# Performance work log

Hardware: AMD Instinct MI355X
Metric: run time of the kernel (lower is better)

The kernel has to match this reference:

```python
import jax, jax.numpy as jnp
from jax import lax
import numpy as np

D_MODEL = 1024
BATCH = 16
SEQ = 2048
DEPTH = 1

N_MOD = 6
NORM_EPS = 1e-6
RWKV_HEAD_DIM = 64
RWKV_HEADS = D_MODEL // RWKV_HEAD_DIM
RWKV_WIDTH = RWKV_HEADS * RWKV_HEAD_DIM
DECAY_LORA = 64
A_LORA = 64
GATE_LORA = 128
RWKV_GN_EPS = 64e-5
RWKV_COLS = 3 * RWKV_WIDTH + DECAY_LORA + A_LORA + GATE_LORA
ATTN_GROUPS = ((128, 1), (512, 4), (2048, 16))
N_GROUPS = len(ATTN_GROUPS)
HEADS_PER_GROUP = 4
ATTN_HEAD_DIM = 64
ATTN_WIDTH = N_GROUPS * HEADS_PER_GROUP * ATTN_HEAD_DIM
ATTN_OUT_WIDTH = HEADS_PER_GROUP * ATTN_HEAD_DIM
ROPE_DIM = ATTN_HEAD_DIM // 4
ROPE_THETA = 500000.0
IN_SPLITS = (RWKV_COLS, ATTN_WIDTH, ATTN_WIDTH, ATTN_WIDTH, D_MODEL, D_MODEL)
IN_COLS = sum(IN_SPLITS)
PEER_HEADS = 8
PEER_N_KEYS = 128
PEER_N_EXPERTS = PEER_N_KEYS * PEER_N_KEYS
PEER_QUERY_DIM = 256
PEER_HALF = PEER_QUERY_DIM // 2
PEER_TOPK = 16
PEER_CHUNK = 128


def _split(z, sizes):
    offs = np.cumsum(sizes)[:-1].tolist()
    return jnp.split(z, offs, axis=-1)


def rmsnorm(x, g):
    xf = x.astype(jnp.float32)
    y = xf * lax.rsqrt(jnp.mean(xf * xf, axis=-1, keepdims=True) + NORM_EPS)
    return (y * g.astype(jnp.float32)).astype(x.dtype)


def modulate(n, shift, scale):
    return n * (1 + scale[:, None, :]) + shift[:, None, :]


def partial_rope(x, pos):
    half = ROPE_DIM // 2
    inv = ROPE_THETA ** (-jnp.arange(half, dtype=jnp.float32) / half)
    ang = pos.astype(jnp.float32)[:, None] * inv[None, :]
    bshape = (pos.shape[0],) + (1,) * (x.ndim - 3) + (half,)
    cos, sin = jnp.cos(ang).reshape(bshape), jnp.sin(ang).reshape(bshape)
    xf = x.astype(jnp.float32)
    x1, x2, xp = xf[..., :half], xf[..., half:ROPE_DIM], xf[..., ROPE_DIM:]
    out = jnp.concatenate([x1 * cos - x2 * sin, x2 * cos + x1 * sin, xp], axis=-1)
    return out.astype(x.dtype)


def wkv7_scan(r, w, k, v, a, b):
    B, S, H, N = r.shape
    xs = tuple(t.astype(jnp.float32).transpose(1, 0, 2, 3) for t in (r, w, k, v, a, b))

    def step(state, inp):
        r_t, w_t, k_t, v_t, a_t, b_t = inp
        sa = jnp.einsum('bhij,bhj->bhi', state, a_t)
        state = (state * w_t[:, :, None, :] + sa[..., None] * b_t[:, :, None, :]
                 + v_t[..., None] * k_t[:, :, None, :])
        return state, jnp.einsum('bhij,bhj->bhi', state, r_t)

    init = jnp.zeros((B, H, N, N), jnp.float32)
    _, ys = lax.scan(step, init, xs)
    return ys.transpose(1, 0, 2, 3)


def rwkv7_time_mix(z, rwkv_mu, w0, w2, a0, a2, g2, k_k, k_a, r_k, lnx_g, lnx_b):
    B, S, _ = z.shape
    H, N = RWKV_HEADS, RWKV_HEAD_DIM
    z_prev = jnp.pad(z, ((0, 0), (1, 0), (0, 0)))[:, :-1]
    z = z + (z_prev - z) * rwkv_mu
    r, k, v, wl, al, gl = _split(z, (RWKV_WIDTH, RWKV_WIDTH, RWKV_WIDTH, DECAY_LORA, A_LORA, GATE_LORA))
    w = -jax.nn.softplus(-(w0 + jnp.tanh(wl) @ w2)) - 0.5
    decay = jnp.exp(-jnp.exp(w.astype(jnp.float32)))
    a = jax.nn.sigmoid(a0 + al @ a2)
    g = jax.nn.sigmoid(gl) @ g2
    hv = lambda t: t.reshape(B, S, H, N)
    kk = hv(k * k_k).astype(jnp.float32)
    kk = kk / jnp.maximum(jnp.linalg.norm(kk, axis=-1, keepdims=True), 1e-12)
    k = k * (1 + (a - 1) * k_a)
    r_h, k_h, v_h, a_h = hv(r), hv(k), hv(v), hv(a)
    y = wkv7_scan(r_h, hv(decay), k_h, v_h, -kk, kk * a_h)
    mu = jnp.mean(y, axis=-1, keepdims=True)
    var = jnp.mean(jnp.square(y - mu), axis=-1, keepdims=True)
    y = (y - mu) * lax.rsqrt(var + RWKV_GN_EPS) * lnx_g.reshape(H, N) + lnx_b.reshape(H, N)
    y = y + jnp.sum(r_h * k_h * r_k, axis=-1, keepdims=True) * v_h
    return y.reshape(B, S, RWKV_WIDTH).astype(z.dtype) * g


def dilated_group_attention(q, k, v, window, dilation):
    B, S, H, hd = q.shape
    L = S // dilation
    blk = window // dilation
    nb = -(-L // blk)
    Lp = nb * blk

    def to_sub(t):
        t = t.reshape(B, L, dilation, H, hd).transpose(0, 2, 3, 1, 4)
        t = jnp.pad(t, ((0, 0), (0, 0), (0, 0), (0, Lp - L), (0, 0)))
        return t.reshape(B, dilation, H, nb, blk, hd).astype(jnp.float32)

    qb, kb, vb = to_sub(q), to_sub(k), to_sub(v)

    def band(t):
        prev = jnp.pad(t, ((0, 0), (0, 0), (0, 0), (1, 0), (0, 0), (0, 0)))[:, :, :, :-1]
        return jnp.concatenate([prev, t], axis=-2)

    kk, vv = band(kb), band(vb)
    s = jnp.einsum('bdhnqe,bdhnke->bdhnqk', qb, kk) * (hd ** -0.5)
    qi = jnp.arange(blk)[:, None]
    kj = jnp.arange(2 * blk)[None, :]
    dist = blk + qi - kj
    band_mask = (dist >= 0) & (dist <= blk)
    mask = band_mask[None] & ((jnp.arange(nb)[:, None, None] > 0) | (kj[None] >= blk))
    s = jnp.where(mask, s, -jnp.inf)
    lse = jax.nn.logsumexp(s, axis=-1)
    p = jnp.exp(s - lse[..., None])
    o = jnp.einsum('bdhnqk,bdhnke->bdhnqe', p, vv)
    o = o.reshape(B, dilation, H, Lp, hd)[:, :, :, :L].transpose(0, 3, 1, 2, 4).reshape(B, S, H, hd)
    lse = lse.reshape(B, dilation, H, Lp)[..., :L].transpose(0, 3, 1, 2).reshape(B, S, H)
    return o, lse


def dilated_attention(zq, zk, zv, q_norm_g, k_norm_g, pos):
    B, S, _ = zq.shape
    shp = (B, S, N_GROUPS, HEADS_PER_GROUP, ATTN_HEAD_DIM)
    q = partial_rope(rmsnorm(zq.reshape(shp), q_norm_g[:, None, :]), pos)
    k = partial_rope(rmsnorm(zk.reshape(shp), k_norm_g[:, None, :]), pos)
    v = zv.reshape(shp)
    outs, lses = [], []
    for gi, (win, dil) in enumerate(ATTN_GROUPS):
        o, l = dilated_group_attention(q[:, :, gi], k[:, :, gi], v[:, :, gi], win, dil)
        outs.append(o)
        lses.append(l)
    wts = jax.nn.softmax(jnp.stack(lses), axis=0)
    y = jnp.sum(wts[..., None] * jnp.stack(outs), axis=0)
    return y.reshape(B, S, ATTN_OUT_WIDTH).astype(zq.dtype)


def peer(u, peer_wq, peer_k1, peer_k2, peer_u, peer_v):
    B, S, D = u.shape
    q = (u @ peer_wq).reshape(B, S, PEER_HEADS, PEER_QUERY_DIM).astype(jnp.float32)
    s1 = jnp.einsum('bshe,ne->bshn', q[..., :PEER_HALF], peer_k1.astype(jnp.float32))
    s2 = jnp.einsum('bshe,ne->bshn', q[..., PEER_HALF:], peer_k2.astype(jnp.float32))
    v1, i1 = lax.top_k(s1, PEER_TOPK)
    v2, i2 = lax.top_k(s2, PEER_TOPK)
    cshape = (B, S, PEER_HEADS, PEER_TOPK * PEER_TOPK)
    cand = (v1[..., :, None] + v2[..., None, :]).reshape(cshape)
    cidx = (i1[..., :, None] * PEER_N_KEYS + i2[..., None, :]).reshape(cshape)
    top, sel = lax.top_k(cand, PEER_TOPK)
    idx = jnp.take_along_axis(cidx, sel, axis=-1)
    gate = jax.nn.softmax(top, axis=-1)
    n_chunks = (B * S) // PEER_CHUNK
    hk = PEER_HEADS * PEER_TOPK
    u_c = u.reshape(n_chunks, PEER_CHUNK, D)
    i_c = idx.reshape(n_chunks, PEER_CHUNK, hk)
    g_c = gate.reshape(n_chunks, PEER_CHUNK, hk)

    def chunk(args):
        uc, ic, gc = args
        ue = jnp.take(peer_u, ic, axis=0)
        act = jax.nn.gelu(jnp.einsum('cd,ced->ce', uc, ue).astype(jnp.float32), approximate=False)
        ve = jnp.take(peer_v, ic, axis=0)
        return jnp.einsum('ce,ced->cd', (gc * act).astype(ve.dtype), ve)

    out = lax.map(chunk, (u_c, i_c, g_c))
    return out.reshape(B, S, D).astype(u.dtype)


def _layer(x, c, pos, w_ada, b_ada, norm1_g, w_in, rwkv_mu, w0, w2, a0, a2, g2, k_k, k_a, r_k,
           lnx_g, lnx_b, q_norm_g, k_norm_g, w_br_rwkv, w_br_attn, w_out, norm2_g,
           peer_wq, peer_k1, peer_k2, peer_u, peer_v):
    mod = jax.nn.silu(c) @ w_ada + b_ada
    sh1, sc1, gt1, sh2, sc2, gt2 = jnp.split(mod, N_MOD, axis=-1)
    n1 = modulate(rmsnorm(x, norm1_g), sh1, sc1)
    z = n1 @ w_in
    z_rwkv, zq, zk, zv, z_gr, z_ga = _split(z, IN_SPLITS)
    y_r = rwkv7_time_mix(z_rwkv, rwkv_mu, w0, w2, a0, a2, g2, k_k, k_a, r_k, lnx_g, lnx_b)
    y_a = dilated_attention(zq, zk, zv, q_norm_g, k_norm_g, pos)
    merged = jax.nn.sigmoid(z_gr) * (y_r @ w_br_rwkv) + jax.nn.sigmoid(z_ga) * (y_a @ w_br_attn)
    h = x + gt1[:, None, :] * (merged @ w_out)
    n2 = modulate(rmsnorm(h, norm2_g), sh2, sc2)
    return h + gt2[:, None, :] * peer(n2, peer_wq, peer_k1, peer_k2, peer_u, peer_v)


def setup_inputs(seed: int = 0) -> dict:
    key = jax.random.key(seed)
    ks = iter(jax.random.split(key, 32))
    f32 = jnp.float32
    D, L = D_MODEL, DEPTH

    def nrm(shape, scale):
        return jax.random.normal(next(ks), shape, f32) * scale

    return {
        'x': nrm((BATCH, SEQ, D), 1.0),
        'c': nrm((BATCH, D), 1.0),
        'w_ada': nrm((L, D, N_MOD * D), 0.2 * D ** -0.5),
        'b_ada': nrm((L, N_MOD * D), 0.02),
        'norm1_g': 1.0 + nrm((L, D), 0.05),
        'w_in': nrm((L, D, IN_COLS), D ** -0.5),
        'rwkv_mu': jax.random.uniform(next(ks), (L, RWKV_COLS), f32, 0.05, 0.95),
        'w0': nrm((L, RWKV_WIDTH), 0.5) - 1.0,
        'w2': nrm((L, DECAY_LORA, RWKV_WIDTH), 0.5 * DECAY_LORA ** -0.5),
        'a0': nrm((L, RWKV_WIDTH), 0.3),
        'a2': nrm((L, A_LORA, RWKV_WIDTH), A_LORA ** -0.5),
        'g2': nrm((L, GATE_LORA, RWKV_WIDTH), GATE_LORA ** -0.5),
        'k_k': 0.85 + nrm((L, RWKV_WIDTH), 0.05),
        'k_a': 1.0 + nrm((L, RWKV_WIDTH), 0.05),
        'r_k': nrm((L, RWKV_HEADS, RWKV_HEAD_DIM), 0.1),
        'lnx_g': 1.0 + nrm((L, RWKV_WIDTH), 0.05),
        'lnx_b': nrm((L, RWKV_WIDTH), 0.02),
        'q_norm_g': 1.0 + nrm((L, N_GROUPS, ATTN_HEAD_DIM), 0.05),
        'k_norm_g': 1.0 + nrm((L, N_GROUPS, ATTN_HEAD_DIM), 0.05),
        'w_br_rwkv': nrm((L, RWKV_WIDTH, D), RWKV_WIDTH ** -0.5),
        'w_br_attn': nrm((L, ATTN_OUT_WIDTH, D), ATTN_OUT_WIDTH ** -0.5),
        'w_out': nrm((L, D, D), D ** -0.5),
        'norm2_g': 1.0 + nrm((L, D), 0.05),
        'peer_wq': nrm((L, D, PEER_HEADS * PEER_QUERY_DIM), D ** -0.5),
        'peer_k1': nrm((L, PEER_N_KEYS, PEER_HALF), PEER_HALF ** -0.5),
        'peer_k2': nrm((L, PEER_N_KEYS, PEER_HALF), PEER_HALF ** -0.5),
        'peer_u': nrm((L, PEER_N_EXPERTS, D), D ** -0.5),
        'peer_v': nrm((L, PEER_N_EXPERTS, D), PEER_HEADS ** -0.5),
    }


def reference(x, c, w_ada, b_ada, norm1_g, w_in, rwkv_mu, w0, w2, a0, a2, g2, k_k, k_a, r_k,
              lnx_g, lnx_b, q_norm_g, k_norm_g, w_br_rwkv, w_br_attn, w_out, norm2_g,
              peer_wq, peer_k1, peer_k2, peer_u, peer_v):
    pos = jnp.arange(x.shape[1], dtype=jnp.int32)
    h = x
    for l in range(DEPTH):
        h = _layer(h, c, pos, w_ada[l], b_ada[l], norm1_g[l], w_in[l], rwkv_mu[l], w0[l], w2[l],
# ... rest of the reference not shown
```

## Files before the change

kernel.hip:

```cpp
#include <hip/hip_runtime.h>
#include <hip/hip_cooperative_groups.h>
#include <cstdio>
#include <cstdint>
namespace cg = cooperative_groups;

#ifndef MULTI
#define MULTI 0
#endif
#ifndef DUP
#define DUP -1
#endif

typedef unsigned short u16;
using bf16x8 = __attribute__((ext_vector_type(8))) short;
using bf16x4 = __attribute__((ext_vector_type(4))) short;
using f32x4  = __attribute__((ext_vector_type(4))) float;
using u32x4  = __attribute__((ext_vector_type(4))) unsigned int;
using f32x2  = __attribute__((ext_vector_type(2))) float;

#define DEVINL __device__ __forceinline__

constexpr int T = 32768;
constexpr int SMEM_BYTES = 79872;

// ... 549 lines not shown
    const size_t tok = it / 96;
    const int rem = (int)(it - tok * 96);
    const int hd = rem >> 2, qd = rem & 3;
    const int isk = hd >= 12;
    const int grp = (isk ? hd - 12 : hd) >> 2;
    u16* ptr = p.z_attn + tok * 2304 + hd * 64 + qd * 16;
    uint4 a = *(const uint4*)ptr, c = *(const uint4*)(ptr + 8);
    const uint32_t wv[8] = {a.x, a.y, a.z, a.w, c.x, c.y, c.z, c.w};
    float xv[16];
#pragma unroll
    for (int i = 0; i < 8; ++i) { xv[2 * i] = bflo(wv[i]); xv[2 * i + 1] = bfhi(wv[i]); }
    float ss = 0.f;
#pragma unroll
    for (int i = 0; i < 16; ++i) ss += xv[i] * xv[i];
    ss = quad_sum(ss);
    float rstd = rsqrtf(ss * (1.f / 64.f) + 1e-6f);
    if (!isk) rstd *= 0.125f;
    const float* gp = (isk ? p.kng : p.qng) + grp * 64 + qd * 16;
#pragma unroll
    for (int i = 0; i < 16; ++i) xv[i] = xv[i] * rstd * gp[i];
    if (qd == 0) {
      const float fp = (float)(tok & 2047);
#pragma unroll
      for (int i = 0; i < 8; ++i) {
        float ang = fp * inv_f[i];
        float n = rintf(ang * 0.15915494309189535f);
        float rr = fmaf(-n, 6.2831854820251465f, ang);
        rr = fmaf(-n, -1.7484555e-7f, rr);
        float cs = __cosf(rr), sn = __sinf(rr);
        float x1 = xv[i], x2 = xv[i + 8];
        xv[i] = x1 * cs - x2 * sn;
        xv[i + 8] = x2 * cs + x1 * sn;
      }
    }
    uint32_t o[8];
#pragma unroll
    for (int i = 0; i < 8; ++i) o[i] = pack2(xv[2 * i], xv[2 * i + 1]);
    *(uint4*)ptr = make_uint4(o[0], o[1], o[2], o[3]);
    *(uint4*)(ptr + 8) = make_uint4(o[4], o[5], o[6], o[7]);
  }
}

constexpr int TC = 16;
struct ScanLds {
  float w[TC][64], k[TC][64], a[TC][64], b[TC][64], r[TC][64], v[TC][64], y[TC][64];
  float bonus[TC];
  u16 g[TC][64];
  float cst[8][64];
  float mul[256];
  u16 xw[TC][72], xa[TC][72], xg[TC][136];
  u16 w2s[64][72], a2s[64][72], g2s[64][136];
};
static_assert(sizeof(ScanLds) <= 79872, "scan lds");

DEVINL void rwkv_scan_unit(const Params& p, const u16* X, int unit, char* smem) {
  ScanLds& L = *(ScanLds*)smem;
  const int tid = threadIdx.x, lane = tid & 63, wid = tid >> 6;
  const int b = unit >> 4, h = unit & 15;
  const int fr = lane & 15, fq = lane >> 4;
  const int pt = tid >> 4, pc = (tid & 15) * 4;
  const int rp = tid >> 3, cq = tid & 7;

  __syncthreads();
  {
    const float* srcs[8] = {p.mu + h * 64, p.mu + 1024 + h * 64, p.mu + 2048 + h * 64, p.k_k + h * 64,
                            p.k_a + h * 64, p.r_k + h * 64, p.lnx_g + h * 64, p.lnx_b + h * 64};
#pragma unroll
    for (int i = 0; i < 8; ++i)
      if (tid < 64) L.cst[i][tid] = srcs[i][tid];
    L.mul[tid] = p.mu[3072 + tid];
    const int c = tid >> 2, qq = tid & 3;
    const u16* w2p = p.w2t + (size_t)(h * 64 + c) * 64 + qq * 16;
    const u16* a2p = p.a2t + (size_t)(h * 64 + c) * 64 + qq * 16;
    const u16* g2p = p.g2t + (size_t)(h * 64 + c) * 128 + qq * 32;
    *(u32x4*)&L.w2s[c][qq * 16] = *(const u32x4*)w2p;
    *(u32x4*)&L.w2s[c][qq * 16 + 8] = *(const u32x4*)(w2p + 8);
    *(u32x4*)&L.a2s[c][qq * 16] = *(const u32x4*)a2p;
    *(u32x4*)&L.a2s[c][qq * 16 + 8] = *(const u32x4*)(a2p + 8);
#pragma unroll
    for (int i = 0; i < 4; ++i) *(u32x4*)&L.g2s[c][qq * 32 + i * 8] = *(const u32x4*)(g2p + i * 8);
  }
  const int chn = h * 64 + wid * 16 + fr;
  const float w0c = p.w0[chn], a0c = p.a0[chn];
  const int ec = h * 64 + pc;
  const int lc = (tid & 15) * 16;

  f32x2 S2[2][4];
#pragma unroll
  for (int r_ = 0; r_ < 2; ++r_)
#pragma unroll
    for (int j = 0; j < 4; ++j) S2[r_][j] = (f32x2){0.f, 0.f};

  const size_t tok0 = (size_t)b * 2048;
  uint2 pr0, pr1, pk0, pk1, pv0, pv1;
  uint4 pl0, pl1;
#define PREFETCH(t0_)                                                                                    \
  {                                                                                                      \
    const int t_ = (t0_) + pt;                                                                           \
    const u16* zr_ = p.z_rkv + (tok0 + t_) * 3072 + ec;                                                  \
    pr0 = *(const uint2*)(zr_); pk0 = *(const uint2*)(zr_ + 1024); pv0 = *(const uint2*)(zr_ + 2048);    \
    const u16* xl_ = X + (tok0 + t_) * 256 + lc;                                                         \
    pl0 = *(const uint4*)(xl_); pl1 = *(const uint4*)(xl_ + 8);                                          \
    if (t_ > 0) {                                                                                        \
      pr1 = *(const uint2*)(zr_ - 3072); pk1 = *(const uint2*)(zr_ - 3072 + 1024);                       \
      pv1 = *(const uint2*)(zr_ - 3072 + 2048);                                                          \
    } else {                                                                                             \
      pr1 = make_uint2(0, 0); pk1 = make_uint2(0, 0); pv1 = make_uint2(0, 0);                            \
    }                                                                                                    \
  }
  __syncthreads();
  PREFETCH(0)

  for (int t0 = 0; t0 < 2048; t0 += TC) {
    float r4[4], k4[4], v4[4];
    {
      const float4 mu_r = *(const float4*)&L.cst[0][pc], mu_k = *(const float4*)&L.cst[1][pc], mu_v = *(const float4*)&L.cst[2][pc];
      float c, q;
      c = bflo(pr0.x); q = bflo(pr1.x); r4[0] = c + (q - c) * mu_r.x;
      c = bfhi(pr0.x); q = bfhi(pr1.x); r4[1] = c + (q - c) * mu_r.y;
      c = bflo(pr0.y); q = bflo(pr1.y); r4[2] = c + (q - c) * mu_r.z;
      c = bfhi(pr0.y); q = bfhi(pr1.y); r4[3] = c + (q - c) * mu_r.w;
      c = bflo(pk0.x); q = bflo(pk1.x); k4[0] = c + (q - c) * mu_k.x;
      c = bfhi(pk0.x); q = bfhi(pk1.x); k4[1] = c + (q - c) * mu_k.y;
      c = bflo(pk0.y); q = bflo(pk1.y); k4[2] = c + (q - c) * mu_k.z;
      c = bfhi(pk0.y); q = bfhi(pk1.y); k4[3] = c + (q - c) * mu_k.w;
      c = bflo(pv0.x); q = bflo(pv1.x); v4[0] = c + (q - c) * mu_v.x;
      c = bfhi(pv0.x); q = bfhi(pv1.x); v4[1] = c + (q - c) * mu_v.y;
      c = bflo(pv0.y); q = bflo(pv1.y); v4[2] = c + (q - c) * mu_v.z;
      c = bfhi(pv0.y); q = bfhi(pv1.y); v4[3] = c + (q - c) * mu_v.w;
    }
    *(float4*)&L.r[pt][pc] = make_float4(r4[0], r4[1], r4[2], r4[3]);
    *(float4*)&L.v[pt][pc] = make_float4(v4[0], v4[1], v4[2], v4[3]);
    {
      u16* dstp = (lc < 64) ? &L.xw[pt][lc] : (lc < 128) ? &L.xa[pt][lc - 64] : &L.xg[pt][lc - 128];
      *(uint4*)dstp = pl0;
      *(uint4*)(dstp + 8) = pl1;
    }
    __syncthreads();
    {
      f32x4 cw = {0.f, 0.f, 0.f, 0.f}, ca = {0.f, 0.f, 0.f, 0.f}, cg_ = {0.f, 0.f, 0.f, 0.f};
#pragma unroll
      for (int ks = 0; ks < 2; ++ks) {
        bf16x8 xa_ = *(const bf16x8*)&L.xw[fr][ks * 32 + fq * 8];
        cw = __builtin_amdgcn_mfma_f32_16x16x32_bf16(xa_, *(const bf16x8*)&L.w2s[wid * 16 + fr][ks * 32 + fq * 8], cw, 0, 0, 0);
        bf16x8 xb_ = *(const bf16x8*)&L.xa[fr][ks * 32 + fq * 8];
        ca = __builtin_amdgcn_mfma_f32_16x16x32_bf16(xb_, *(const bf16x8*)&L.a2s[wid * 16 + fr][ks * 32 + fq * 8], ca, 0, 0, 0);
      }
#pragma unroll
      for (int ks = 0; ks < 4; ++ks) {
        bf16x8 xc_ = *(const bf16x8*)&L.xg[fr][ks * 32 + fq * 8];
        cg_ = __builtin_amdgcn_mfma_f32_16x16x32_bf16(xc_, *(const bf16x8*)&L.g2s[wid * 16 + fr][ks * 32 + fq * 8], cg_, 0, 0, 0);
      }
      const int ch = wid * 16 + fr;
      float cum[4];
      cum[0] = __expf(-0.6065306597126334f * sigm(w0c + cw[0]));
#pragma unroll
      for (int j = 1; j < 4; ++j) cum[j] = cum[j - 1] * __expf(-0.6065306597126334f * sigm(w0c + cw[j]));
      {
        const float t0_ = __shfl(cum[3], fr), t1_ = __shfl(cum[3], fr + 16), t2_ = __shfl(cum[3], fr + 32);
        const float pre_ = (fq == 0) ? 1.f : (fq == 1) ? t0_ : (fq == 2) ? t0_ * t1_ : t0_ * t1_ * t2_;
#pragma unroll
        for (int j = 0; j < 4; ++j) cum[j] *= pre_;
      }
#pragma unroll
      for (int j = 0; j < 4; ++j) {
        int tk = fq * 4 + j;
        L.w[tk][ch] = cum[j];
        L.y[tk][ch] = sigm(a0c + ca[j]);
        L.g[tk][ch] = f2bf(cg_[j]);
      }
    }
    __syncthreads();
    {
      float4 al4 = *(const float4*)&L.y[pt][pc];
      const float4 kk_c = *(const float4*)&L.cst[3][pc], ka_c = *(const float4*)&L.cst[4][pc], rk_c = *(const float4*)&L.cst[5][pc];
      float kk0 = k4[0] * kk_c.x, kk1 = k4[1] * kk_c.y, kk2 = k4[2] * kk_c.z, kk3 = k4[3] * kk_c.w;
      float ss = row16_sum(kk0 * kk0 + kk1 * kk1 + kk2 * kk2 + kk3 * kk3);
      float inv = 1.f / fmaxf(sqrtf(ss), 1e-12f);
      kk0 *= inv; kk1 *= inv; kk2 *= inv; kk3 *= inv;
      const float4 wi = *(const float4*)&L.w[pt][pc];
      float4 we = make_float4(1.f, 1.f, 1.f, 1.f);
      if (pt > 0) we = *(const float4*)&L.w[pt - 1][pc];
      const float ri0 = 1.f / wi.x, ri1 = 1.f / wi.y, ri2 = 1.f / wi.z, ri3 = 1.f / wi.w;
      *(float4*)&L.a[pt][pc] = make_float4(-kk0 * we.x, -kk1 * we.y, -kk2 * we.z, -kk3 * we.w);
      *(float4*)&L.b[pt][pc] = make_float4(kk0 * al4.x * ri0, kk1 * al4.y * ri1, kk2 * al4.z * ri2, kk3 * al4.w * ri3);
      *(float4*)&L.r[pt][pc] = make_float4(r4[0] * wi.x, r4[1] * wi.y, r4[2] * wi.z, r4[3] * wi.w);
      float km0 = k4[0] * (1.f + (al4.x - 1.f) * ka_c.x);
      float km1 = k4[1] * (1.f + (al4.y - 1.f) * ka_c.y);
      float km2 = k4[2] * (1.f + (al4.z - 1.f) * ka_c.z);
      float km3 = k4[3] * (1.f + (al4.w - 1.f) * ka_c.w);
      *(float4*)&L.k[pt][pc] = make_float4(km0 * ri0, km1 * ri1, km2 * ri2, km3 * ri3);
      float bs = row16_sum(r4[0] * km0 * rk_c.x + r4[1] * km1 * rk_c.y + r4[2] * km2 * rk_c.z + r4[3] * km3 * rk_c.w);
      if ((tid & 15) == 0) L.bonus[pt] = bs;
    }
    if (t0 + TC < 2048) PREFETCH(t0 + TC)
    __syncthreads();
    {
#define LDVEC(dst, arr, t)                                         \
  {                                                                \
    const f32x4* p4_ = (const f32x4*)&L.arr[t][cq * 8];            \
    f32x4 v0_ = p4_[0], v1_ = p4_[1];                              \
    dst[0] = (f32x2){v0_[0], v0_[1]}; dst[1] = (f32x2){v0_[2], v0_[3]}; \
    dst[2] = (f32x2){v1_[0], v1_[1]}; dst[3] = (f32x2){v1_[2], v1_[3]}; \
  }
      f32x2 cA[4];
      LDVEC(cA, a, 0)
      f32x2 cv = *(const f32x2*)&L.v[0][rp * 2];
#pragma unroll 2
      for (int t = 0; t < TC; ++t) {
        f32x2 nA[4], cB[4], cK[4], cR[4];
        const int tn = (t + 1 < TC) ? t + 1 : t;
        LDVEC(cB, b, t) LDVEC(cK, k, t)
        LDVEC(nA, a, tn)
        const f32x2 nv = *(const f32x2*)&L.v[tn][rp * 2];
        LDVEC(cR, r, t)
        f32x2 p0 = S2[0][0] * cA[0], p1 = S2[0][1] * cA[1], q0 = S2[1][0] * cA[0], q1 = S2[1][1] * cA[1];
        p0 = S2[0][2] * cA[2] + p0; p1 = S2[0][3] * cA[3] + p1; q0 = S2[1][2] * cA[2] + q0; q1 = S2[1][3] * cA[3] + q1;
        p0 = p0 + p1; q0 = q0 + q1;
        const float sa0 = oct_sum(p0[0] + p0[1]);
        const float sa1 = oct_sum(q0[0] + q0[1]);
        const f32x2 sav0 = {sa0, sa0}, sav1 = {sa1, sa1}, vv0 = {cv[0], cv[0]}, vv1 = {cv[1], cv[1]};
#pragma unroll
        for (int j = 0; j < 4; ++j) {
          S2[0][j] = sav0 * cB[j] + (vv0 * cK[j] + S2[0][j]);
          S2[1][j] = sav1 * cB[j] + (vv1 * cK[j] + S2[1][j]);
        }
        f32x2 y0 = S2[0][0] * cR[0], y1 = S2[0][1] * cR[1], z0 = S2[1][0] * cR[0], z1 = S2[1][1] * cR[1];
        y0 = S2[0][2] * cR[2] + y0; y1 = S2[0][3] * cR[3] + y1; z0 = S2[1][2] * cR[2] + z0; z1 = S2[1][3] * cR[3] + z1;
        y0 = y0 + y1; z0 = z0 + z1;
        const float ya = oct_sum(y0[0] + y0[1]);
        const float yb = oct_sum(z0[0] + z0[1]);
        if (cq == 0) *(f32x2*)&L.y[t][rp * 2] = (f32x2){ya, yb};
#pragma unroll
        for (int j = 0; j < 4; ++j) cA[j] = nA[j];
        cv = nv;
      }
      {
        f32x2 wl[4];
        LDVEC(wl, w, TC - 1)
#pragma unroll
        for (int j = 0; j < 4; ++j) { S2[0][j] = S2[0][j] * wl[j]; S2[1][j] = S2[1][j] * wl[j]; }
      }
#undef LDVEC
    }
    __syncthreads();
    {
      const float4 lg_c = *(const float4*)&L.cst[6][pc], lb_c = *(const float4*)&L.cst[7][pc];
      float4 y4 = *(const float4*)&L.y[pt][pc];
      float4 g4;
      {
        uint2 gq = *(const uint2*)&L.g[pt][pc];
        g4 = make_float4(bflo(gq.x), bfhi(gq.x), bflo(gq.y), bfhi(gq.y));
      }
      float4 vv = *(const float4*)&L.v[pt][pc];
      float bs = L.bonus[pt];
      float mean = row16_sum(y4.x + y4.y + y4.z + y4.w) * (1.f / 64.f);
      float d0 = y4.x - mean, d1 = y4.y - mean, d2 = y4.z - mean, d3 = y4.w - mean;
      float var = row16_sum(d0 * d0 + d1 * d1 + d2 * d2 + d3 * d3) * (1.f / 64.f);
      float rs = rsqrtf(var + 64e-5f);
      float o0 = (d0 * rs * lg_c.x + lb_c.x + bs * vv.x) * g4.x;
      float o1 = (d1 * rs * lg_c.y + lb_c.y + bs * vv.y) * g4.y;
      float o2 = (d2 * rs * lg_c.z + lb_c.z + bs * vv.z) * g4.z;
      float o3 = (d3 * rs * lg_c.w + lb_c.w + bs * vv.w) * g4.w;
      uint2 o; o.x = pack2(o0, o1); o.y = pack2(o2, o3);
      *(uint2*)(p.bufB + (tok0 + t0 + pt) * 1024 + ec) = o;
    }
    __syncthreads();
  }
}

struct AttnLds {
  u16 q[64][72];
  u16 k[192][72];
  u16 vt[64][200];
};

DEVINL void attn_unit(const Params& p, int u, char* smem) {
  AttnLds& L = *(AttnLds*)smem;
  const int tid = threadIdx.x, lane = tid & 63, wid = tid >> 6;
  const int fr = lane & 15, fq = lane >> 4;
  const int g = u >> 11;
  int rem = u & 2047;
  const int b = rem >> 7; rem &= 127;
  const int hh = rem >> 5;
  const int w = rem & 31;
  const int dsh = g * 2;
  const int d = 1 << dsh;
  const int nqb = 32 >> dsh;
  const int r = w / nqb, qb = w % nqb;
  const int l0 = qb * 64;
  const int kl0 = l0 - 128;
  const int gh = g * 4 + hh;
  const size_t tokb = (size_t)b * 2048;
  const int rowi = tid >> 2, qd = tid & 3;

  __syncthreads();
#pragma unroll 1
  for (int pass = 0; pass < 7; ++pass) {
    int kind = (pass == 0) ? 0 : (pass < 4 ? 1 : 2);
    int lrow = (pass == 0) ? rowi : (pass < 4 ? (pass - 1) * 64 + rowi : (pass - 4) * 64 + rowi);
    int sub = (kind == 0) ? (l0 + lrow) : (kl0 + lrow);
    bool valid = sub >= 0;
    int pos = sub * d + r;
    float xv[16];
    if (valid) {
      const u16* src = p.z_attn + (tokb + pos) * 2304 + kind * 768 + gh * 64 + qd * 16;
      uint4 a = *(const uint4*)src, c = *(const uint4*)(src + 8);
      uint32_t wv[8] = {a.x, a.y, a.z, a.w, c.x, c.y, c.z, c.w};
#pragma unroll
      for (int i = 0; i < 8; ++i) { xv[2 * i] = bflo(wv[i]); xv[2 * i + 1] = bfhi(wv[i]); }
    } else {
#pragma unroll
      for (int i = 0; i < 16; ++i) xv[i] = 0.f;
    }
    if (kind < 2) {
      uint32_t o[8];
#pragma unroll
      for (int i = 0; i < 8; ++i) o[i] = pack2(xv[2 * i], xv[2 * i + 1]);
      u16* dst = (kind == 0) ? &L.q[lrow][qd * 16] : &L.k[lrow][qd * 16];
      *(uint4*)dst = make_uint4(o[0], o[1], o[2], o[3]);
      *(uint4*)(dst + 8) = make_uint4(o[4], o[5], o[6], o[7]);
    } else {
#pragma unroll
      for (int i = 0; i < 16; ++i) L.vt[qd * 16 + i][lrow] = f2bf(xv[i]);
    }
  }
  __syncthreads();
  bf16x8 qf[2];
#pragma unroll
  for (int ks = 0; ks < 2; ++ks) qf[ks] = *(const bf16x8*)&L.q[wid * 16 + fr][ks * 32 + fq * 8];
  f32x4 sc[9];
#pragma unroll
  for (int i = 0; i < 9; ++i) {
    int kt = wid + i;
    f32x4 a = {0.f, 0.f, 0.f, 0.f};
#pragma unroll
    for (int ks = 0; ks < 2; ++ks) {
      bf16x8 kf = *(const bf16x8*)&L.k[kt * 16 + fr][ks * 32 + fq * 8];
      a = __builtin_amdgcn_mfma_f32_16x16x32_bf16(kf, qf[ks], a, 0, 0, 0);
    }
    sc[i] = a;
  }
  const int ql = wid * 16 + fr;
  float mx = -1e30f;
#pragma unroll
  for (int i = 0; i < 9; ++i)
#pragma unroll
    for (int j = 0; j < 4; ++j) {
      int kl = (wid + i) * 16 + fq * 4 + j;
      bool ok = (kl >= ql) && (kl <= ql + 128) && (kl0 + kl >= 0);
      float s = ok ? sc[i][j] : -1e30f;
      sc[i][j] = s;
      mx = fmaxf(mx, s);
    }
  mx = fmaxf(mx, __shfl_xor(mx, 16));
  mx = fmaxf(mx, __shfl_xor(mx, 32));
  float lsum = 0.f;
  bf16x4 pf[9];
#pragma unroll
  for (int i = 0; i < 9; ++i) {
    float e0 = __expf(sc[i][0] - mx), e1 = __expf(sc[i][1] - mx), e2 = __expf(sc[i][2] - mx), e3 = __expf(sc[i][3] - mx);
    lsum += (e0 + e1) + (e2 + e3);
    pf[i][0] = (short)f2bf(e0); pf[i][1] = (short)f2bf(e1); pf[i][2] = (short)f2bf(e2); pf[i][3] = (short)f2bf(e3);
  }
  lsum += __shfl_xor(lsum, 16);
  lsum += __shfl_xor(lsum, 32);
  f32x4 oacc[4];
#pragma unroll
  for (int db = 0; db < 4; ++db) oacc[db] = (f32x4){0.f, 0.f, 0.f, 0.f};
#pragma unroll
  for (int i = 0; i < 9; ++i) {
    int kt = wid + i;
#pragma unroll
    for (int db = 0; db < 4; ++db) {
      bf16x4 vf = *(const bf16x4*)&L.vt[db * 16 + fr][kt * 16 + fq * 4];
      oacc[db] = __builtin_amdgcn_mfma_f32_16x16x16bf16_1k(vf, pf[i], oacc[db], 0, 0, 0);
    }
  }
  const float invl = 1.f / lsum;
  const int posq = (l0 + ql) * d + r;
  u16* od = p.z_attn + (tokb + posq) * 2304 + gh * 64;
#pragma unroll
  for (int db = 0; db < 4; ++db) {
    uint2 o;
    o.x = pack2(oacc[db][0] * invl, oacc[db][1] * invl);
    o.y = pack2(oacc[db][2] * invl, oacc[db][3] * invl);
    *(uint2*)(od + db * 16 + fq * 4) = o;
  }
  if (fq == 0) p.lse[((size_t)g * T + tokb + posq) * 4 + hh] = mx + __logf(lsum);
}

DEVINL void attn_merge(const Params& p) {
  u16* ya = p.z_lora;
  const size_t n = (size_t)T * 32;
// ... 71 lines not shown
  const int nblk = gridDim.x >> 1, bidx = blockIdx.x >> 1;
  u16(*sK)[136] = (u16(*)[136])smem;
  float* sS = (float*)(smem + 128 * 136 * 2);
  __syncthreads();
  {
    const u16* kb = role ? p.k2b : p.k1b;
    for (int c = tid; c < 128 * 16; c += 256) {
      const int r = c >> 4, ch = c & 15;
      *(u32x4*)&sK[r][ch * 8] = *(const u32x4*)(kb + r * 128 + ch * 8);
    }
  }
  __syncthreads();
  float* lvr = lv + (size_t)role * T * 128;
  int* lir = li + (size_t)role * T * 128;
  for (int unit = bidx; unit < 4096; unit += nblk) {
    const int tok0 = (unit >> 1) * 16, hsel = unit & 1;
    const int head = hsel * 4 + wid;
    bf16x8 af[4];
#pragma unroll
    for (int ks = 0; ks < 4; ++ks)
      af[ks] = *(const bf16x8*)(qp + (size_t)(tok0 + fr) * 2048 + head * 256 + role * 128 + ks * 32 + fq * 8);
    __syncthreads();
#pragma unroll
    for (int nt = 0; nt < 8; ++nt) {
      f32x4 a = {0.f, 0.f, 0.f, 0.f};
#pragma unroll
      for (int ks = 0; ks < 4; ++ks) {
        bf16x8 bfg = *(const bf16x8*)&sK[nt * 16 + fr][ks * 32 + fq * 8];
        a = __builtin_amdgcn_mfma_f32_16x16x32_bf16(af[ks], bfg, a, 0, 0, 0);
      }
      const int key = nt * 16 + fr;
#pragma unroll
      for (int j = 0; j < 4; ++j) sS[(wid * 16 + fq * 4 + j) * RS + (key >> 5) * 33 + (key & 31)] = a[j];
    }
    __syncthreads();
    const int inst = tid >> 2, part = tid & 3;
    const float* row = sS + inst * RS;
    uint32_t top[16], grp[16];
#pragma unroll
    for (int i = 0; i < 16; ++i) {
      top[i] = (sortable(row[part * 33 + i]) & 0xFFFFFF80u) | (uint32_t)(127 - (part * 32 + i));
      grp[i] = (sortable(row[part * 33 + 16 + i]) & 0xFFFFFF80u) | (uint32_t)(127 - (part * 32 + 16 + i));
    }
    bitonic_sort_desc16(top);
    bitonic_sort_desc16(grp);
#pragma unroll
    for (int i = 0; i < 16; ++i) top[i] = max(top[i], grp[15 - i]);
    bitonic_merge_desc16(top);
#pragma unroll
    for (int i = 0; i < 16; ++i) grp[i] = dpp_u<0xB1>(top[i]);
#pragma unroll
    for (int i = 0; i < 16; ++i) top[i] = max(top[i], grp[15 - i]);
    bitonic_merge_desc16(top);
#pragma unroll
    for (int i = 0; i < 16; ++i) grp[i] = dpp_u<0x4E>(top[i]);
#pragma unroll
    for (int i = 0; i < 16; ++i) top[i] = max(top[i], grp[15 - i]);
    bitonic_merge_desc16(top);
    if (part == 0) {
      const int tk = inst & 15, hl = inst >> 4;
      const size_t ob = ((size_t)(tok0 + tk) * 8 + hsel * 4 + hl) * 16;
#pragma unroll
      for (int q4 = 0; q4 < 4; ++q4) {
        const int k0 = 127 - (int)(top[q4 * 4] & 127u), k1 = 127 - (int)(top[q4 * 4 + 1] & 127u);
        const int k2 = 127 - (int)(top[q4 * 4 + 2] & 127u), k3 = 127 - (int)(top[q4 * 4 + 3] & 127u);
        *(float4*)(lvr + ob + q4 * 4) = make_float4(row[(k0 >> 5) * 33 + (k0 & 31)], row[(k1 >> 5) * 33 + (k1 & 31)],
                                                    row[(k2 >> 5) * 33 + (k2 & 31)], row[(k3 >> 5) * 33 + (k3 & 31)]);
        *(int4*)(lir + ob + q4 * 4) = make_int4(k0, k1, k2, k3);
      }
    }
  }
}

DEVINL void peer_route_b(const float* lv, const int* li, int* idx_out, float* gate_out) {
  const float* lv1 = lv; const float* lv2 = lv + (size_t)T * 128;
  const int* li1 = li; const int* li2 = li + (size_t)T * 128;
  for (size_t it = (size_t)blockIdx.x * 256 + threadIdx.x; it < (size_t)T * 8; it += (size_t)gridDim.x * 256) {
    const size_t ob = it * 16;
    float v1[16], v2[16];
#pragma unroll
    for (int q = 0; q < 4; ++q) {
      float4 a = *(const float4*)(lv1 + ob + q * 4), b = *(const float4*)(lv2 + ob + q * 4);
      v1[q * 4] = a.x; v1[q * 4 + 1] = a.y; v1[q * 4 + 2] = a.z; v1[q * 4 + 3] = a.w;
      v2[q * 4] = b.x; v2[q * 4 + 1] = b.y; v2[q * 4 + 2] = b.z; v2[q * 4 + 3] = b.w;
    }
    uint32_t top[16];
#pragma unroll
    for (int j = 0; j < 16; ++j) top[j] = 0u;
#pragma unroll
    for (int i = 0; i < 16; ++i)
#pragma unroll
      for (int j = 0; j < 16; ++j)
        if ((i + 1) * (j + 1) <= 16) {
          uint32_t key = (sortable(v1[i] + v2[j]) & 0xFFFFFF00u) | (uint32_t)(255 - (i * 16 + j));
#pragma unroll
          for (int s_ = 0; s_ < 16; ++s_) {
            uint32_t hi = max(top[s_], key);
            key = min(top[s_], key);
            top[s_] = hi;
          }
        }
    float val[16];
    int eid[16];
    float mx = -1e30f;
#pragma unroll
    for (int s_ = 0; s_ < 16; ++s_) {
      const int cidx = 255 - (int)(top[s_] & 255u);
      const int i = cidx >> 4, j = cidx & 15;
      val[s_] = lv1[ob + i] + lv2[ob + j];
      eid[s_] = li1[ob + i] * 128 + li2[ob + j];
      mx = fmaxf(mx, val[s_]);
    }
    float sum = 0.f;
#pragma unroll
    for (int s_ = 0; s_ < 16; ++s_) { val[s_] = __expf(val[s_] - mx); sum += val[s_]; }
    const float inv = 1.f / sum;
#pragma unroll
    for (int s4 = 0; s4 < 4; ++s4) {
      *(int4*)(idx_out + ob + s4 * 4) = make_int4(eid[s4 * 4], eid[s4 * 4 + 1], eid[s4 * 4 + 2], eid[s4 * 4 + 3]);
      *(float4*)(gate_out + ob + s4 * 4) = make_float4(val[s4 * 4] * inv, val[s4 * 4 + 1] * inv, val[s4 * 4 + 2] * inv, val[s4 * 4 + 3] * inv);
    }
  }
}

DEVINL void dec16(const uint2& w, f32x2 (&d)[8]) {
  d[0] = __builtin_amdgcn_cvt_scalef32_pk_f32_fp4(w.x, 1.0f, 0);
  d[1] = __builtin_amdgcn_cvt_scalef32_pk_f32_fp4(w.x, 1.0f, 1);
  d[2] = __builtin_amdgcn_cvt_scalef32_pk_f32_fp4(w.x, 1.0f, 2);
  d[3] = __builtin_amdgcn_cvt_scalef32_pk_f32_fp4(w.x, 1.0f, 3);
  d[4] = __builtin_amdgcn_cvt_scalef32_pk_f32_fp4(w.y, 1.0f, 0);
  d[5] = __builtin_amdgcn_cvt_scalef32_pk_f32_fp4(w.y, 1.0f, 1);
  d[6] = __builtin_amdgcn_cvt_scalef32_pk_f32_fp4(w.y, 1.0f, 2);
  d[7] = __builtin_amdgcn_cvt_scalef32_pk_f32_fp4(w.y, 1.0f, 3);
}

DEVINL void peer_gather(const Params& p, const u16* n2, const int* idx, const float* gate, u16* dry = nullptr) {
  const int lane = threadIdx.x & 63, wid = threadIdx.x >> 6;
  const int nw = gridDim.x * 4;
  const unsigned char* ub4 = (const unsigned char*)p.ub;
  const unsigned char* vb4 = (const unsigned char*)p.vb;
  for (int tok = blockIdx.x * 4 + wid; tok < T; tok += nw) {
    f32x2 xn[8], acc2[8];
    {
      const uint4* np = (const uint4*)(n2 + (size_t)tok * 1024 + lane * 16);
      uint4 a = np[0], c = np[1];
      uint32_t wv[8] = {a.x, a.y, a.z, a.w, c.x, c.y, c.z, c.w};
#pragma unroll
      for (int i = 0; i < 8; ++i) xn[i] = (f32x2){bflo(wv[i]), bfhi(wv[i])};
    }
#pragma unroll
    for (int i = 0; i < 8; ++i) acc2[i] = (f32x2){0.f, 0.f};
    const int id0 = idx[(size_t)tok * 128 + lane], id1 = idx[(size_t)tok * 128 + 64 + lane];
    const float g0 = gate[(size_t)tok * 128 + lane], g1 = gate[(size_t)tok * 128 + 64 + lane];
#pragma unroll 1
    for (int e = 0; e < 128; e += 16) {
      const int idv = (e < 64) ? id0 : id1;
      const float gv = (e < 64) ? g0 : g1;
      const int eb = e & 63;
      uint2 ur[16], vr[16];
      float us[16], vs[16];
#pragma unroll
      for (int q = 0; q < 16; ++q) {
        const int id = __builtin_amdgcn_readlane(idv, eb + q);
        ur[q] = *(const uint2*)(ub4 + (size_t)id * 512 + lane * 8);
        vr[q] = *(const uint2*)(vb4 + (size_t)id * 512 + lane * 8);
        us[q] = p.usc[id];
        vs[q] = p.vsc[id];
      }
      float mine = 0.f;
#pragma unroll
      for (int q = 0; q < 16; ++q) {
        f32x2 d[8];
        dec16(ur[q], d);
        f32x2 s0 = xn[0] * d[0], s1 = xn[1] * d[1];
        s0 = xn[2] * d[2] + s0; s1 = xn[3] * d[3] + s1;
        s0 = xn[4] * d[4] + s0; s1 = xn[5] * d[5] + s1;
        s0 = xn[6] * d[6] + s0; s1 = xn[7] * d[7] + s1;
        s0 = s0 + s1;
        float pr = row16_sum(s0[0] + s0[1]) * us[q];
        mine = ((lane & 15) == q) ? pr : mine;
      }
      mine += __shfl_xor(mine, 16);
      mine += __shfl_xor(mine, 32);
      const float gl = __shfl(gv, eb + (lane & 15));
      const float coefv = gl * 0.5f * mine * (1.f + erff(mine * 0.7071067811865476f));
#pragma unroll
      for (int q = 0; q < 16; ++q) {
        const float coef = __int_as_float(__builtin_amdgcn_readlane(__float_as_int(coefv), q)) * vs[q];
        const f32x2 c2 = {coef, coef};
        f32x2 d[8];
        dec16(vr[q], d);
#pragma unroll
        for (int i = 0; i < 8; ++i) acc2[i] = c2 * d[i] + acc2[i];
      }
    }
    float acc[16];
#pragma unroll
    for (int i = 0; i < 8; ++i) { acc[2 * i] = acc2[i][0]; acc[2 * i + 1] = acc2[i][1]; }
    const float* gt2 = p.mod + (tok >> 11) * 6144 + 5120 + lane * 16;
    float* op = p.out + (size_t)tok * 1024 + lane * 16;
#pragma unroll
    for (int i = 0; i < 4; ++i) {
      float4 hv = *(const float4*)(op + i * 4);
      float4 gv4 = *(const float4*)(gt2 + i * 4);
      hv.x += gv4.x * acc[i * 4]; hv.y += gv4.y * acc[i * 4 + 1];
      hv.z += gv4.z * acc[i * 4 + 2]; hv.w += gv4.w * acc[i * 4 + 3];
      if (dry) {
        uint2 o; o.x = pack2(hv.x, hv.y); o.y = pack2(hv.z, hv.w);
        *(uint2*)(dry + (size_t)tok * 1024 + lane * 16 + i * 4) = o;
      } else {
        *(float4*)(op + i * 4) = hv;
      }
    }
  }
}


#define XB_TMO      128
#define XB_XCNT(j)  (256  + 64 * (j))
#define XB_XSUB(j)  (1280 + 64 * (j))
#define XB_XGEN(j)  (2304 + 64 * (j))
#define XB_TOP      3328
#define XB_TOPGEN   3392
#define XCD_BAR_WORDS 3456
#define XB_SPIN_CAP (1u << 18)
#define LAS __attribute__((address_space(3)))
DEVINL unsigned xb_ld(unsigned* p) { return __hip_atomic_load(p, __ATOMIC_RELAXED, __HIP_MEMORY_SCOPE_AGENT); }
DEVINL unsigned xb_add(unsigned* p, unsigned v) { return __hip_atomic_fetch_add(p, v, __ATOMIC_RELAXED, __HIP_MEMORY_SCOPE_AGENT); }
DEVINL unsigned xb_xcc_id() { return (unsigned)__builtin_amdgcn_s_getreg((3 << 11) | 20) & 0xFu; }
#define XB_SPIN(cond, bar) do { unsigned _sp = 0; while (cond) { __builtin_amdgcn_s_sleep(1); \
    if ((++_sp & 255u) == 0u) { if (xb_ld(&(bar)[XB_TMO])) break; if (_sp > XB_SPIN_CAP) { atomicAdd(&(bar)[XB_TMO], 1u); break; } } } } while (0)
struct XcdBarrier { unsigned* bar; unsigned x; volatile LAS unsigned* st; };
DEVINL XcdBarrier xcd_barrier_post(unsigned* bar, volatile LAS unsigned* st) {
  XcdBarrier b; b.bar = bar; b.x = xb_xcc_id(); b.st = st;
  if (threadIdx.x == 0) (void)xb_add(&bar[XB_XCNT(b.x)], 1u);
  return b;
}
DEVINL void xcd_barrier_complete(unsigned* bar, unsigned x, unsigned& nloc, unsigned& nx) {
  const unsigned G = gridDim.x * gridDim.y * gridDim.z;
  unsigned sum, cnt, mine, sp = 0u;
  for (;;) {
    sum = 0u; cnt = 0u; mine = 0u;
#pragma unroll
    for (unsigned j = 0; j < 16; ++j) { const unsigned c = xb_ld(&bar[XB_XCNT(j)]); sum += c; cnt += (c > 0u) ? 1u : 0u; mine = (j == x) ? c : mine; }
    if (sum == G) break;
    __builtin_amdgcn_s_sleep(1);
    if ((++sp & 255u) == 0u) { if (xb_ld(&bar[XB_TMO])) break; if (sp > XB_SPIN_CAP) { atomicAdd(&bar[XB_TMO], 1u); break; } }
  }
  nloc = mine > 0u ? mine : 1u; nx = cnt > 0u ? cnt : 1u;
}
DEVINL void xcd_barrier(const XcdBarrier& b) {
  asm volatile("s_waitcnt vmcnt(0)" ::: "memory");
  __syncthreads();
  if (threadIdx.x == 0) {
    unsigned* bar = b.bar;
    __builtin_amdgcn_s_waitcnt(0);
    unsigned nloc = b.st[0], nx = b.st[1];
    if (nloc == 0u) { xcd_barrier_complete(bar, b.x, nloc, nx); b.st[0] = nloc; b.st[1] = nx; }
    const unsigned old = xb_add(&bar[XB_XSUB(b.x)], 1u);
    const unsigned gen = old / nloc;
    if (old + 1u == (gen + 1u) * nloc) {
      __builtin_amdgcn_fence(__ATOMIC_RELEASE, "agent");
      asm volatile("s_waitcnt vmcnt(0)" ::: "memory");
      const unsigned og = xb_add(&bar[XB_TOP], 1u);
      const unsigned tg = og / nx;
      if (og + 1u == (tg + 1u) * nx) xb_add(&bar[XB_TOPGEN], 1u);
      else XB_SPIN(xb_ld(&bar[XB_TOPGEN]) == tg, bar);
      __builtin_amdgcn_fence(__ATOMIC_ACQUIRE, "agent");
      xb_add(&bar[XB_XGEN(b.x)], 1u);
      asm volatile("s_waitcnt vmcnt(0)" ::: "memory");
    } else {
      XB_SPIN(xb_ld(&bar[XB_XGEN(b.x)]) == gen, bar);
      __builtin_amdgcn_fence(__ATOMIC_ACQUIRE, "agent");
      asm volatile("s_waitcnt vmcnt(0)" ::: "memory");
    }
  }
  __syncthreads();
}

DEVINL void run_phase(const Params& p, int ph, char* smem, int cu_role = 0) {
  const int G = gridDim.x;
  u16* merged = p.z_rkv;
  u16* qpeer = p.z_rkv;
  int* pidx = (int*)p.z_attn;
  float* pgate = (float*)(p.z_attn + (size_t)T * 128 * 2);
  float* plv = (float*)((char*)p.z_attn + (size_t)T * 128 * 8);
  int* pli = (int*)((char*)p.z_attn + (size_t)T * 128 * 16);
  u16* X = (u16*)((char*)p.ub + (size_t)16384 * 1024);
  switch (ph) {
    case 0: phase0(p, smem); break;
    case 1:
      norm_rows_fp8(p);
      for (int t = blockIdx.x; t < 1920; t += G) transpose_tile_fp8(p, t, smem);
      break;
    case 2: {
      if (cu_role & 1) __builtin_amdgcn_s_sleep(22);
      Epi1 e{p};
      for_tiles(256, 60, [&](int mt, int nt) { gemm_tile<true>(p.bufB, 1024, p.w_in_t, 1024, 1024, mt * 128, nt * 128, smem, e); });
    } break;
    case 3: {
      int* sh = (int*)smem;
      const int role = cu_role;
      for (int pass = 0; pass < 2; ++pass) {
        const bool do_scan = (pass == 0) == (role == 0);
        if (do_scan) {
          for (;;) {
            __syncthreads();
            if (threadIdx.x == 0) sh[1] = atomicAdd(&p.ctr[2048], 1);
            __syncthreads();
            const int u = sh[1];
            if (u >= 256) break;
            rwkv_scan_unit(p, X, u, smem);
          }
        } else {
          for (;;) {
            __syncthreads();
            if (threadIdx.x == 0) sh[1] = atomicAdd(&p.ctr[2049], 1);
            __syncthreads();
            const int u = sh[1];
            if (u >= 6144) break;
            attn_unit(p, u, smem);
          }
          if (pass == 0) { late_transpose_queue(p, smem); cvt_fp4_queue(p, smem); }
        }
      }
      late_transpose_queue(p, smem);
      cvt_fp4_queue(p, smem);
    } break;
    case 4: attn_merge(p); break;
    case 15: prep_phase(p, X); break;
    case 5: {
      if (cu_role & 1) __builtin_amdgcn_s_sleep(22);
      Epi5a ea{p, merged};
      Epi5b eb{p, merged};
      for_tiles(256, 8, [&](int mt, int nt) {
        gemm_tile(p.bufB, 1024, p.w_br_r_t, 1024, 1024, mt * 128, nt * 128, smem, ea);
        gemm_tile(p.z_lora, 256, p.w_br_a_t, 256, 256, mt * 128, nt * 128, smem, eb);
      });
    } break;
    case 6: {
      if (cu_role & 1) __builtin_amdgcn_s_sleep(22);
// ... 124 lines not shown
```

Before: 2.919 ms.

## Apply RWKV decay per step in scan; butterfly-reduce PEER dot products

The RWKV chunk scan drops the cumulative-decay rescaling trick, which needed a cumulative product, reciprocals and a final state rescale. Instead it multiplies the state by the per-step decay inside the recurrence, which costs an extra LDS load of w each step. In the PEER gather, the per-expert row16 reductions are replaced by a transposed DPP butterfly that reduces 16 partial sums together. The usc/vsc scale lookups are hoisted to one load per lane and broadcast with shuffles instead of 32 scalar-indexed loads per group. The scan change removes the numerical risk from reciprocals of small cumulative decays but adds work to the serial loop.

```diff
diff --git a/kernel.hip b/kernel.hip
--- a/kernel.hip
+++ b/kernel.hip
@@ -725,20 +725,10 @@
         cg_ = __builtin_amdgcn_mfma_f32_16x16x32_bf16(xc_, *(const bf16x8*)&L.g2s[wid * 16 + fr][ks * 32 + fq * 8], cg_, 0, 0, 0);
       }
       const int ch = wid * 16 + fr;
-      float cum[4];
-      cum[0] = __expf(-0.6065306597126334f * sigm(w0c + cw[0]));
-#pragma unroll
-      for (int j = 1; j < 4; ++j) cum[j] = cum[j - 1] * __expf(-0.6065306597126334f * sigm(w0c + cw[j]));
-      {
-        const float t0_ = __shfl(cum[3], fr), t1_ = __shfl(cum[3], fr + 16), t2_ = __shfl(cum[3], fr + 32);
-        const float pre_ = (fq == 0) ? 1.f : (fq == 1) ? t0_ : (fq == 2) ? t0_ * t1_ : t0_ * t1_ * t2_;
-#pragma unroll
-        for (int j = 0; j < 4; ++j) cum[j] *= pre_;
-      }
 #pragma unroll
       for (int j = 0; j < 4; ++j) {
         int tk = fq * 4 + j;
-        L.w[tk][ch] = cum[j];
+        L.w[tk][ch] = __expf(-0.6065306597126334f * sigm(w0c + cw[j]));
         L.y[tk][ch] = sigm(a0c + ca[j]);
         L.g[tk][ch] = f2bf(cg_[j]);
       }
@@ -751,18 +741,13 @@
       float ss = row16_sum(kk0 * kk0 + kk1 * kk1 + kk2 * kk2 + kk3 * kk3);
       float inv = 1.f / fmaxf(sqrtf(ss), 1e-12f);
       kk0 *= inv; kk1 *= inv; kk2 *= inv; kk3 *= inv;
-      const float4 wi = *(const float4*)&L.w[pt][pc];
-      float4 we = make_float4(1.f, 1.f, 1.f, 1.f);
-      if (pt > 0) we = *(const float4*)&L.w[pt - 1][pc];
-      const float ri0 = 1.f / wi.x, ri1 = 1.f / wi.y, ri2 = 1.f / wi.z, ri3 = 1.f / wi.w;
-      *(float4*)&L.a[pt][pc] = make_float4(-kk0 * we.x, -kk1 * we.y, -kk2 * we.z, -kk3 * we.w);
-      *(float4*)&L.b[pt][pc] = make_float4(kk0 * al4.x * ri0, kk1 * al4.y * ri1, kk2 * al4.z * ri2, kk3 * al4.w * ri3);
-      *(float4*)&L.r[pt][pc] = make_float4(r4[0] * wi.x, r4[1] * wi.y, r4[2] * wi.z, r4[3] * wi.w);
+      *(float4*)&L.a[pt][pc] = make_float4(-kk0, -kk1, -kk2, -kk3);
+      *(float4*)&L.b[pt][pc] = make_float4(kk0 * al4.x, kk1 * al4.y, kk2 * al4.z, kk3 * al4.w);
       float km0 = k4[0] * (1.f + (al4.x - 1.f) * ka_c.x);
       float km1 = k4[1] * (1.f + (al4.y - 1.f) * ka_c.y);
       float km2 = k4[2] * (1.f + (al4.z - 1.f) * ka_c.z);
       float km3 = k4[3] * (1.f + (al4.w - 1.f) * ka_c.w);
-      *(float4*)&L.k[pt][pc] = make_float4(km0 * ri0, km1 * ri1, km2 * ri2, km3 * ri3);
+      *(float4*)&L.k[pt][pc] = make_float4(km0, km1, km2, km3);
       float bs = row16_sum(r4[0] * km0 * rk_c.x + r4[1] * km1 * rk_c.y + r4[2] * km2 * rk_c.z + r4[3] * km3 * rk_c.w);
       if ((tid & 15) == 0) L.bonus[pt] = bs;
     }
@@ -781,9 +766,9 @@
       f32x2 cv = *(const f32x2*)&L.v[0][rp * 2];
 #pragma unroll 2
       for (int t = 0; t < TC; ++t) {
-        f32x2 nA[4], cB[4], cK[4], cR[4];
+        f32x2 nA[4], cW[4], cB[4], cK[4], cR[4];
         const int tn = (t + 1 < TC) ? t + 1 : t;
-        LDVEC(cB, b, t) LDVEC(cK, k, t)
+        LDVEC(cW, w, t) LDVEC(cB, b, t) LDVEC(cK, k, t)
         LDVEC(nA, a, tn)
         const f32x2 nv = *(const f32x2*)&L.v[tn][rp * 2];
         LDVEC(cR, r, t)
@@ -795,8 +780,8 @@
         const f32x2 sav0 = {sa0, sa0}, sav1 = {sa1, sa1}, vv0 = {cv[0], cv[0]}, vv1 = {cv[1], cv[1]};
 #pragma unroll
         for (int j = 0; j < 4; ++j) {
-          S2[0][j] = sav0 * cB[j] + (vv0 * cK[j] + S2[0][j]);
-          S2[1][j] = sav1 * cB[j] + (vv1 * cK[j] + S2[1][j]);
+          S2[0][j] = S2[0][j] * cW[j] + (sav0 * cB[j] + vv0 * cK[j]);
+          S2[1][j] = S2[1][j] * cW[j] + (sav1 * cB[j] + vv1 * cK[j]);
         }
         f32x2 y0 = S2[0][0] * cR[0], y1 = S2[0][1] * cR[1], z0 = S2[1][0] * cR[0], z1 = S2[1][1] * cR[1];
         y0 = S2[0][2] * cR[2] + y0; y1 = S2[0][3] * cR[3] + y1; z0 = S2[1][2] * cR[2] + z0; z1 = S2[1][3] * cR[3] + z1;
@@ -807,12 +792,6 @@
 #pragma unroll
         for (int j = 0; j < 4; ++j) cA[j] = nA[j];
         cv = nv;
-      }
-      {
-        f32x2 wl[4];
-        LDVEC(wl, w, TC - 1)
-#pragma unroll
-        for (int j = 0; j < 4; ++j) { S2[0][j] = S2[0][j] * wl[j]; S2[1][j] = S2[1][j] * wl[j]; }
       }
 #undef LDVEC
     }
@@ -1190,22 +1169,21 @@
     for (int i = 0; i < 8; ++i) acc2[i] = (f32x2){0.f, 0.f};
     const int id0 = idx[(size_t)tok * 128 + lane], id1 = idx[(size_t)tok * 128 + 64 + lane];
     const float g0 = gate[(size_t)tok * 128 + lane], g1 = gate[(size_t)tok * 128 + 64 + lane];
+    const float us0 = p.usc[id0], us1 = p.usc[id1];
+    const float gvs0 = g0 * p.vsc[id0], gvs1 = g1 * p.vsc[id1];
+    const bool b3 = (lane & 8) != 0, b2 = (lane & 4) != 0, b1 = (lane & 2) != 0, b0 = (lane & 1) != 0;
 #pragma unroll 1
     for (int e = 0; e < 128; e += 16) {
       const int idv = (e < 64) ? id0 : id1;
-      const float gv = (e < 64) ? g0 : g1;
       const int eb = e & 63;
       uint2 ur[16], vr[16];
-      float us[16], vs[16];
 #pragma unroll
       for (int q = 0; q < 16; ++q) {
         const int id = __builtin_amdgcn_readlane(idv, eb + q);
         ur[q] = *(const uint2*)(ub4 + (size_t)id * 512 + lane * 8);
         vr[q] = *(const uint2*)(vb4 + (size_t)id * 512 + lane * 8);
-        us[q] = p.usc[id];
-        vs[q] = p.vsc[id];
-      }
-      float mine = 0.f;
+      }
+      float pr[16];
 #pragma unroll
       for (int q = 0; q < 16; ++q) {
         f32x2 d[8];
@@ -1215,16 +1193,24 @@
         s0 = xn[4] * d[4] + s0; s1 = xn[5] * d[5] + s1;
         s0 = xn[6] * d[6] + s0; s1 = xn[7] * d[7] + s1;
         s0 = s0 + s1;
-        float pr = row16_sum(s0[0] + s0[1]) * us[q];
-        mine = ((lane & 15) == q) ? pr : mine;
-      }
+        pr[q] = s0[0] + s0[1];
+      }
+      float ra[8], rb[4], rc[2];
+#pragma unroll
+      for (int q = 0; q < 8; ++q) ra[q] = (b3 ? pr[q + 8] : pr[q]) + dpp_f<0x128>(b3 ? pr[q] : pr[q + 8]);
+#pragma unroll
+      for (int q = 0; q < 4; ++q) rb[q] = (b2 ? ra[q + 4] : ra[q]) + dpp_f<0x141>(b2 ? ra[q] : ra[q + 4]);
+#pragma unroll
+      for (int q = 0; q < 2; ++q) rc[q] = (b1 ? rb[q + 2] : rb[q]) + dpp_f<0x4E>(b1 ? rb[q] : rb[q + 2]);
+      float mine = (b0 ? rc[1] : rc[0]) + dpp_f<0xB1>(b0 ? rc[0] : rc[1]);
       mine += __shfl_xor(mine, 16);
       mine += __shfl_xor(mine, 32);
-      const float gl = __shfl(gv, eb + (lane & 15));
-      const float coefv = gl * 0.5f * mine * (1.f + erff(mine * 0.7071067811865476f));
+      const int sl = eb + (lane & 15);
+      const float act = mine * __shfl((e < 64) ? us0 : us1, sl);
+      const float coefv = __shfl((e < 64) ? gvs0 : gvs1, sl) * 0.5f * act * (1.f + erff(act * 0.7071067811865476f));
 #pragma unroll
       for (int q = 0; q < 16; ++q) {
-        const float coef = __int_as_float(__builtin_amdgcn_readlane(__float_as_int(coefv), q)) * vs[q];
+        const float coef = __int_as_float(__builtin_amdgcn_readlane(__float_as_int(coefv), q));
         const f32x2 c2 = {coef, coef};
         f32x2 d[8];
         dec16(vr[q], d);
```

Result: faster. 2.857 ms (-2.1%).
